# Optimization experiments

Hardware: AMD Instinct MI355X
Metric: run time of the kernel (lower is better)

## Reference

```python
"""Hybrid decoder trunk (2 layers) with Hymba-style parallel head groups.

Each layer: RMSNorm -> ONE combined input projection whose columns are partitioned
among three causal token mixers running in parallel on the same normalised input:
  A) multi-head latent attention (low-rank compressed q and kv, decoupled rotary key),
  B) differential attention (two softmax maps per head, difference weights the values,
     learned lambda, per-head RMSNorm scaled by (1 - lambda_init)),
  C) sliding-window (128) grouped-query attention with learned per-head sinks, in banded
     128-position blocks.
Head-group outputs are concatenated and passed through ONE output projection, added to the
residual; then RMSNorm -> dense SwiGLU FFN -> residual. A single T5 relative-position bias
table (32 causal log buckets x heads of B and C) is shared by both layers. 16 learned meta
tokens are prepended (positions 0..15) in a leading 128-slot block (slots 16..127 are
masked padding), so real tokens start exactly on a block boundary; they are dropped at the end.

Inputs: x (BATCH, SEQ, D_MODEL) float32 plus parameters (see setup_inputs).
Output: (BATCH, SEQ, D_MODEL).
"""
import math
import jax, jax.numpy as jnp
from jax import lax

D_MODEL = 1024
BATCH = 4
SEQ = 8192
DEPTH = 2

N_META = 16
BLK = 128
META_BLK = BLK

MLA_HEADS = 6
MLA_Q_RANK = 256
MLA_KV_RANK = 128
MLA_NOPE = 64
MLA_ROPE = 32
MLA_V = 64
ROPE_THETA = 10000.0

DIFF_HEADS = 4
DIFF_QK = 32
DIFF_V = 2 * DIFF_QK

SWA_HEADS = 6
SWA_KV_HEADS = 2
SWA_HD = 64
WINDOW = 128

REL_BUCKETS = 32
REL_MAX_DIST = 128
N_BIAS_HEADS = DIFF_HEADS + SWA_HEADS

D_FF = -(-(8 * D_MODEL) // (3 * 256)) * 256
NEG_INF = -1e30

IN_WIDTHS = (MLA_Q_RANK, MLA_KV_RANK, MLA_ROPE,
             DIFF_HEADS * 2 * DIFF_QK, DIFF_HEADS * 2 * DIFF_QK, DIFF_HEADS * DIFF_V,
             SWA_HEADS * SWA_HD, SWA_KV_HEADS * SWA_HD, SWA_KV_HEADS * SWA_HD)
D_IN = sum(IN_WIDTHS)
IN_OFFSETS = tuple(sum(IN_WIDTHS[:i + 1]) for i in range(len(IN_WIDTHS) - 1))
D_MIX = MLA_HEADS * MLA_V + DIFF_HEADS * DIFF_V + SWA_HEADS * SWA_HD


def rms_norm(x, g, eps=1e-6):
    xf = x.astype(jnp.float32)
    y = xf * lax.rsqrt(jnp.mean(xf * xf, axis=-1, keepdims=True) + eps)
    return (y * g.astype(jnp.float32)).astype(x.dtype)


def rotate(x, cos, sin):
    x1, x2 = jnp.split(x, 2, axis=-1)
    return jnp.concatenate([x1 * cos - x2 * sin, x2 * cos + x1 * sin], axis=-1)


def t5_bucket(q_pos, k_pos):
    """Causal T5 bucket of distance n = q_pos - k_pos >= 0."""
    n = jnp.maximum(q_pos - k_pos, 0)
    max_exact = REL_BUCKETS // 2
    nf = jnp.maximum(n, max_exact).astype(jnp.float32)
    large = max_exact + (jnp.log(nf / max_exact) / math.log(REL_MAX_DIST / max_exact)
                         * (REL_BUCKETS - max_exact)).astype(jnp.int32)
    large = jnp.minimum(large, REL_BUCKETS - 1)
    return jnp.where(n < max_exact, n, large)


def masked_softmax(logits, mask):
    z = jnp.where(mask, logits.astype(jnp.float32), NEG_INF)
    return jax.nn.softmax(z, axis=-1)


def mla_mixer(c_q, c_kv, k_rope, q_norm, w_qb, kv_norm, w_kvb, cos, sin, idx, valid):
    B, L, _ = c_q.shape
    q = (rms_norm(c_q, q_norm) @ w_qb).reshape(B, L, MLA_HEADS, MLA_NOPE + MLA_ROPE)
    q_nope = q[..., :MLA_NOPE]
    q_rot = rotate(q[..., MLA_NOPE:], cos[None, :, None], sin[None, :, None])
    kv = (rms_norm(c_kv, kv_norm) @ w_kvb).reshape(B, L, MLA_HEADS, MLA_NOPE + MLA_V)
    k_nope, v = kv[..., :MLA_NOPE], kv[..., MLA_NOPE:]
    k_rot = rotate(k_rope, cos[None], sin[None])
    scale = (MLA_NOPE + MLA_ROPE) ** -0.5

    def one_block(i):
        s = i * BLK
        qn = lax.dynamic_slice_in_dim(q_nope, s, BLK, axis=1)
        qr = lax.dynamic_slice_in_dim(q_rot, s, BLK, axis=1)
        logits = (jnp.einsum('bqhd,bkhd->bhqk', qn, k_nope)
                  + jnp.einsum('bqhd,bkd->bhqk', qr, k_rot)) * scale
        q_idx = s + jnp.arange(BLK)
        mask = (idx[None, :] <= q_idx[:, None]) & valid[None, :]
        p = masked_softmax(logits, mask).astype(v.dtype)
        return jnp.einsum('bhqk,bkhd->bqhd', p, v)

    out = lax.map(one_block, jnp.arange(L // BLK))
    return out.transpose(1, 0, 2, 3, 4).reshape(B, L, MLA_HEADS * MLA_V)


def diff_mixer(q, k, v, lam_p, sub_g, lam_init, bias_tab, pos, idx, valid):
    B, L, _ = q.shape
    q = q.reshape(B, L, DIFF_HEADS, 2, DIFF_QK)
    k = k.reshape(B, L, DIFF_HEADS, 2, DIFF_QK)
    v = v.reshape(B, L, DIFF_HEADS, DIFF_V)
    lp = lam_p.astype(jnp.float32)
    lam = jnp.exp(jnp.sum(lp[0] * lp[1])) - jnp.exp(jnp.sum(lp[2] * lp[3])) + lam_init
    scale = DIFF_QK ** -0.5

    def one_block(i):
        s = i * BLK
        qb = lax.dynamic_slice_in_dim(q, s, BLK, axis=1)
        q_idx = s + jnp.arange(BLK)
        q_pos = lax.dynamic_slice_in_dim(pos, s, BLK)
        bias = bias_tab[t5_bucket(q_pos[:, None], pos[None, :])]
        bias = bias.transpose(2, 0, 1).astype(jnp.float32)
        logits = jnp.einsum('bqhcd,bkhcd->bchqk', qb, k).astype(jnp.float32) * scale + bias[None, None]
        mask = (idx[None, :] <= q_idx[:, None]) & valid[None, :]
        p = masked_softmax(logits, mask)
        attn = (p[:, 0] - lam * p[:, 1]).astype(v.dtype)
        return jnp.einsum('bhqk,bkhd->bqhd', attn, v)

    out = lax.map(one_block, jnp.arange(L // BLK))
    out = out.transpose(1, 0, 2, 3, 4).reshape(B, L, DIFF_HEADS, DIFF_V)
    out = rms_norm(out, sub_g) * (1.0 - lam_init)
    return out.reshape(B, L, DIFF_HEADS * DIFF_V)


def swa_mixer(q, k, v, sinks, bias_tab, pos, real):
    B, L, _ = q.shape
    nb = L // BLK
    G, R = SWA_KV_HEADS, SWA_HEADS // SWA_KV_HEADS
    qb = q.reshape(B, nb, BLK, G, R, SWA_HD)
    kb = k.reshape(B, nb, BLK, G, SWA_HD)
    vb = v.reshape(B, nb, BLK, G, SWA_HD)

    def band(t, meta):
        prev = jnp.concatenate([t[:, :1], t[:, :-1]], axis=1)
        meta_b = jnp.broadcast_to(meta[:, None], (B, nb) + meta.shape[1:])
        return jnp.concatenate([meta_b, prev, t], axis=2)

    keys = band(kb, k.reshape(B, L, G, SWA_HD)[:, :N_META])
    vals = band(vb, v.reshape(B, L, G, SWA_HD)[:, :N_META])
    K = N_META + 2 * BLK
    blk = jnp.arange(nb)
    ar = jnp.arange(BLK)
    q_idx = blk[:, None] * BLK + ar[None, :]
    prev_idx = jnp.maximum(blk - 1, 0)[:, None] * BLK + ar[None, :]
    k_idx = jnp.concatenate([jnp.broadcast_to(jnp.arange(N_META), (nb, N_META)), prev_idx, q_idx], axis=1)
    in_band = jnp.arange(K) >= N_META
    q_pos, k_pos = pos[q_idx], pos[k_idx]
    causal = k_idx[:, None, :] <= q_idx[:, :, None]
    window_ok = (q_pos[:, :, None] - k_pos[:, None, :]) < WINDOW
    mask = causal & jnp.where(in_band[None, None, :], real[k_idx][:, None, :] & window_ok, True)
    bias = bias_tab[t5_bucket(q_pos[:, :, None], k_pos[:, None, :])]
    bias = bias.transpose(0, 3, 1, 2).reshape(nb, G, R, BLK, K).astype(jnp.float32)
    logits = jnp.einsum('bnqgrd,bnkgd->bngrqk', qb, keys).astype(jnp.float32) * (SWA_HD ** -0.5) + bias[None]
    logits = jnp.where(mask[None, :, None, None], logits, NEG_INF)
    sink = sinks.astype(jnp.float32).reshape(G, R)[None, None, :, :, None, None]
    m = jnp.maximum(jnp.max(logits, axis=-1, keepdims=True), sink)
    p = jnp.exp(logits - m)
    p = p / (jnp.sum(p, axis=-1, keepdims=True) + jnp.exp(sink - m))
    out = jnp.einsum('bngrqk,bnkgd->bnqgrd', p.astype(v.dtype), vals)
    return out.reshape(B, L, SWA_HEADS * SWA_HD)


def setup_inputs(seed: int = 0) -> dict:
    key = jax.random.key(seed)
    ks = jax.random.split(key, 20)
    n = jax.random.normal
    f32 = jnp.float32
    return {
        "x": n(ks[0], (BATCH, SEQ, D_MODEL), f32),
        "meta_tokens": n(ks[1], (N_META, D_MODEL), f32),
        "rel_bias": 0.5 * n(ks[2], (REL_BUCKETS, N_BIAS_HEADS), f32),
        "attn_norm": 1.0 + 0.02 * n(ks[3], (DEPTH, D_MODEL), f32),
        "w_in": n(ks[4], (DEPTH, D_MODEL, D_IN), f32) * D_MODEL ** -0.5,
        "mla_q_norm": 1.0 + 0.02 * n(ks[5], (DEPTH, MLA_Q_RANK), f32),
        "mla_w_qb": n(ks[6], (DEPTH, MLA_Q_RANK, MLA_HEADS * (MLA_NOPE + MLA_ROPE)), f32) * MLA_Q_RANK ** -0.5,
        "mla_kv_norm": 1.0 + 0.02 * n(ks[7], (DEPTH, MLA_KV_RANK), f32),
        "mla_w_kvb": n(ks[8], (DEPTH, MLA_KV_RANK, MLA_HEADS * (MLA_NOPE + MLA_V)), f32) * MLA_KV_RANK ** -0.5,
        "diff_lambda": 0.1 * n(ks[9], (DEPTH, 4, DIFF_QK), f32),
        "diff_subln": 1.0 + 0.02 * n(ks[10], (DEPTH, DIFF_V), f32),
        "swa_sinks": n(ks[11], (DEPTH, SWA_HEADS), f32),
        "w_out": n(ks[12], (DEPTH, D_MIX, D_MODEL), f32) * D_MIX ** -0.5,
        "ffn_norm": 1.0 + 0.02 * n(ks[13], (DEPTH, D_MODEL), f32),
        "w_gate": n(ks[14], (DEPTH, D_MODEL, D_FF), f32) * D_MODEL ** -0.5,
        "w_up": n(ks[15], (DEPTH, D_MODEL, D_FF), f32) * D_MODEL ** -0.5,
        "w_down": n(ks[16], (DEPTH, D_FF, D_MODEL), f32) * D_FF ** -0.5,
        "final_norm": 1.0 + 0.02 * n(ks[17], (D_MODEL,), f32),
    }


def reference(x, meta_tokens, rel_bias, attn_norm, w_in, mla_q_norm, mla_w_qb, mla_kv_norm, mla_w_kvb,
              diff_lambda, diff_subln, swa_sinks, w_out, ffn_norm, w_gate, w_up, w_down, final_norm):
    B = x.shape[0]
    meta = jnp.broadcast_to(meta_tokens.astype(x.dtype)[None], (B, N_META, D_MODEL))
    pad = jnp.zeros((B, META_BLK - N_META, D_MODEL), x.dtype)
    h = jnp.concatenate([meta, pad, x], axis=1)
    L = h.shape[1]
    idx = jnp.arange(L)
    real = idx >= META_BLK
    valid = real | (idx < N_META)
    pos = jnp.where(real, idx - META_BLK + N_META, jnp.minimum(idx, N_META - 1))
    inv_freq = ROPE_THETA ** (-jnp.arange(0, MLA_ROPE, 2, dtype=jnp.float32) / MLA_ROPE)
    ang = pos.astype(jnp.float32)[:, None] * inv_freq[None, :]
    cos, sin = jnp.cos(ang).astype(x.dtype), jnp.sin(ang).astype(x.dtype)
    bias_b, bias_c = rel_bias[:, :DIFF_HEADS], rel_bias[:, DIFF_HEADS:]

    for l in range(DEPTH):
        hn = rms_norm(h, attn_norm[l])
        proj = hn @ w_in[l]
        c_q, c_kv, k_rope, dq, dk, dv, sq, sk, sv = jnp.split(proj, IN_OFFSETS, axis=-1)
        y_a = mla_mixer(c_q, c_kv, k_rope, mla_q_norm[l], mla_w_qb[l], mla_kv_norm[l], mla_w_kvb[l],
                        cos, sin, idx, valid)
        lam_init = 0.8 - 0.6 * math.exp(-0.3 * l)
        y_b = diff_mixer(dq, dk, dv, diff_lambda[l], diff_subln[l], lam_init, bias_b, pos, idx, valid)
        y_c = swa_mixer(sq, sk, sv, swa_sinks[l], bias_c, pos, real)
        h = h + jnp.concatenate([y_a, y_b, y_c], axis=-1) @ w_out[l]
        hn = rms_norm(h, ffn_norm[l])
        h = h + (jax.nn.silu(hn @ w_gate[l]) * (hn @ w_up[l])) @ w_down[l]

    h = rms_norm(h, final_norm)
    return h[:, META_BLK:]
```

## Files before the change

### kernel.hip

```cpp
#include <hip/hip_runtime.h>
#include <hip/hip_cooperative_groups.h>
#include <cstdio>
#include <cstdint>
namespace cg = cooperative_groups;

typedef unsigned short bf16_t;
typedef short bf16x8 __attribute__((ext_vector_type(8)));
typedef float f32x4 __attribute__((ext_vector_type(4)));
typedef float f32x16 __attribute__((ext_vector_type(16)));
typedef unsigned u32x2 __attribute__((ext_vector_type(2)));
typedef unsigned u32x4 __attribute__((ext_vector_type(4)));
#define LAS __attribute__((address_space(3)))
typedef LAS unsigned char* ldsp_t;

constexpr int DM = 1024, SEQ = 8192, E = 8256  , NREAL = 32768, ROWS = 33024  ;
constexpr int DFF = 2816, N_IN = 2048, N_GU = 5632;
constexpr float LOG2E = 1.4426950408889634f;
constexpr float QSC_A = 0.10206207261596575f * LOG2E;
constexpr float QSC_D = 0.17677669529663687f * LOG2E;
constexpr float QSC_S = 0.125f * LOG2E;
constexpr float NEG = -1e30f;

constexpr size_t WS_CTL = 0;
constexpr size_t WS_ROPE = 4096;
// ... 157 lines not shown
#pragma unroll
        for (int j = 0; j < 4; ++j) { const float2 cs = rp[j]; o0[j] = v0[j] * cs.x - v1[j] * cs.y; o1[j] = v1[j] * cs.x + v0[j] * cs.y; }
#pragma unroll
        for (int h = 0; h < 6; ++h) { bf16_t* q = ka + ((size_t)(b * 6 + h) * E + e) * 96 + 64 + fq * 4; store4bf(q, o0); store4bf(q + 16, o1); }
      }
      return;
    }
    if (!ok) return;
    if (c32 < 768) { const int cc = c32 - 512, h = cc >> 6; bf16_t* p = qd + ((size_t)(b * 4 + h) * E + e) * 64 + (cc & 63) + fq * 4; store4bf(p, v0 * QSC_D); store4bf(p + 16, v1 * QSC_D); }
    else if (c32 < 1024) { const int cc = c32 - 768, h = cc >> 6; bf16_t* p = kd + ((size_t)(b * 4 + h) * E + e) * 64 + (cc & 63) + fq * 4; store4bf(p, v0); store4bf(p + 16, v1); }
    else if (c32 < 1280) { const int cc = c32 - 1024, h = cc >> 6; bf16_t* p = vtd + ((size_t)(b * 4 + h) * 64 + (cc & 63) + fq * 4) * E + e;
#pragma unroll
      for (int j = 0; j < 4; ++j) { p[(size_t)j * E] = f2bf(v0[j]); p[(size_t)(j + 16) * E] = f2bf(v1[j]); } }
    else if (c32 < 1664) { const int cc = c32 - 1280, h = cc >> 6; bf16_t* p = qs + ((size_t)(b * 6 + h) * E + e) * 64 + (cc & 63) + fq * 4; store4bf(p, v0 * QSC_S); store4bf(p + 16, v1 * QSC_S); }
    else if (c32 < 1792) { const int cc = c32 - 1664, g = cc >> 6; bf16_t* p = ks + ((size_t)(b * 2 + g) * E + e) * 64 + (cc & 63) + fq * 4; store4bf(p, v0); store4bf(p + 16, v1); }
    else if (c32 < 1920) { const int cc = c32 - 1792, g = cc >> 6; bf16_t* p = vts + ((size_t)(b * 2 + g) * 64 + (cc & 63) + fq * 4) * E + e;
#pragma unroll
      for (int j = 0; j < 4; ++j) { p[(size_t)j * E] = f2bf(v0[j]); p[(size_t)(j + 16) * E] = f2bf(v1[j]); } }
  }
  __device__ __forceinline__ void operator()(int row, int cb, int fq, f32x4 a, f32x4 b, f32x4 c, f32x4 d) const { group(row, cb, fq, a, b); group(row, cb + 128, fq, c, d); }
};

struct EpiUp {
  bf16_t *qa, *ka, *vta; const float2* rope; int brow;
  __device__ __forceinline__ void group(int row, int c32, int fq, f32x4 v0, f32x4 v1) const {
    int b, e; if (!row_be(row, b, e)) return;
    const float rs = ((LAS const float*)(lds_raw + RS_OFF))[row - brow];
    if (c32 < 768) {
      if (c32 >= 576) return;
      const int h = c32 / 96, part = (c32 - h * 96) >> 5; const float sc = rs * QSC_A;
      bf16_t* p = qa + ((size_t)(b * 6 + h) * E + e) * 96 + part * 32 + fq * 4;
      if (part < 2) { store4bf(p, v0 * sc); store4bf(p + 16, v1 * sc); }
      else { const float2* rp = rope + pos_of_e(e) * 16 + fq * 4; f32x4 o0, o1;
#pragma unroll
        for (int j = 0; j < 4; ++j) { const float2 cs = rp[j]; o0[j] = (v0[j] * cs.x - v1[j] * cs.y) * sc; o1[j] = (v1[j] * cs.x + v0[j] * cs.y) * sc; }
        store4bf(p, o0); store4bf(p + 16, o1); }
    } else {
      const int cc = c32 - 768, h = cc >> 7, part = (cc & 127) >> 5;
      if (part < 2) { bf16_t* p = ka + ((size_t)(b * 6 + h) * E + e) * 96 + part * 32 + fq * 4; store4bf(p, v0 * rs); store4bf(p + 16, v1 * rs); }
      else { bf16_t* p = vta + ((size_t)(b * 6 + h) * 64 + (part - 2) * 32 + fq * 4) * E + e;
#pragma unroll
        for (int j = 0; j < 4; ++j) { p[(size_t)j * E] = f2bf(v0[j] * rs); p[(size_t)(j + 16) * E] = f2bf(v1[j] * rs); } }
    }
  }
  __device__ __forceinline__ void operator()(int row, int cb, int fq, f32x4 a, f32x4 b, f32x4 c, f32x4 d) const { group(row, cb, fq, a, b); group(row, cb + 128, fq, c, d); }
};

struct EpiResid {
  float* H;
  __device__ __forceinline__ void operator()(int row, int cb, int fq, f32x4 a, f32x4 b, f32x4 c, f32x4 d) const {
    float* p = H + (size_t)row * DM + cb + fq * 4;
    f32x4* p0 = (f32x4*)p; f32x4* p1 = (f32x4*)(p + 16); f32x4* p2 = (f32x4*)(p + 128); f32x4* p3 = (f32x4*)(p + 144);
    const f32x4 h0 = *p0, h1 = *p1, h2 = *p2, h3 = *p3;
    *p0 = h0 + a; *p1 = h1 + b; *p2 = h2 + c; *p3 = h3 + d;
  }
};

__device__ __forceinline__ float silu_mul(float g, float u) { return g * __builtin_amdgcn_rcpf(1.0f + __builtin_amdgcn_exp2f(-g * LOG2E)) * u; }
struct EpiGU {
  bf16_t* act;
  __device__ __forceinline__ void operator()(int row, int cb, int fq, f32x4 g0, f32x4 g1, f32x4 u0, f32x4 u1) const {
    bf16_t* p = act + (size_t)row * DFF + (cb >> 8) * 128 + (cb & 255) + fq * 4; f32x4 o0, o1;
#pragma unroll
    for (int j = 0; j < 4; ++j) { o0[j] = silu_mul(g0[j], u0[j]); o1[j] = silu_mul(g1[j], u1[j]); }
    store4bf(p, o0); store4bf(p + 16, o1);
  }
};

template <class Epi>
__device__ __forceinline__ void gemm_phase(const bf16_t* A, int lda, const bf16_t* Bt, int ldb, int M, int N, int K, Epi& epi) {
  const int nM = M / BM, nN = N / BM;
  for (int i = 0;; ++i) {
    int pm, pn; if (!tile_order(nM, nN, (long)i * gridDim.x + blockIdx.x, pm, pn)) break;
    gemm_tile(A, lda, Bt, ldb, K, pm * BM, pn * BM, epi);
  }
}

__device__ __forceinline__ void up_phase(const bf16_t* cqkv, const bf16_t* wqb, const bf16_t* wkvb, EpiUp& epi) {
  const int tid = ltid(), wid = tid >> 6, lane = tid & 63;
  for (int i = 0;; ++i) {
    int pm, pn; if (!tile_order(ROWS / BM, 6, (long)i * gridDim.x + blockIdx.x, pm, pn)) break;
    const int brow = pm * BM; const bool isq = pn < 3;
    LAS float* rsb = (LAS float*)(lds_raw + RS_OFF);
    for (int rr = 0; rr < 32; ++rr) {
      const int row = brow + wid * 32 + rr; float ss;
      if (isq) { const u32x2 w = *(const u32x2*)(cqkv + (size_t)row * 512 + lane * 4);
        const float a = bf2f(w.x & 0xffff), b = bf2f(w.x >> 16), c = bf2f(w.y & 0xffff), d = bf2f(w.y >> 16); ss = a * a + b * b + c * c + d * d; }
      else { const unsigned w = *(const unsigned*)(cqkv + (size_t)row * 512 + 256 + lane * 2); const float a = bf2f(w & 0xffff), b = bf2f(w >> 16); ss = a * a + b * b; }
      ss = wave_sum(ss);
      if (lane == 0) rsb[wid * 32 + rr] = rsqrtf(ss * (isq ? 1.0f / 256.0f : 1.0f / 128.0f) + 1e-6f);
    }
    epi.brow = brow;
    if (isq) gemm_tile(cqkv, 512, wqb, 256, 256, brow, pn * BM, epi);
    else {
      struct Shift { EpiUp* e; __device__ __forceinline__ void operator()(int row, int cb, int fq, f32x4 a, f32x4 b, f32x4 c, f32x4 d) const { (*e)(row, cb + 768, fq, a, b, c, d); } } sh{&epi};
      gemm_tile(cqkv + 256, 512, wkvb, 256, 256, brow, (pn - 3) * BM, sh);
    }
  }
}

__device__ __forceinline__ void norm_phase(const float* H, const float* g, bf16_t* HN) {
  const int lane = ltid() & 63, gw = blockIdx.x * 8 + (ltid() >> 6), nw = gridDim.x * 8;
  f32x4 gv[4];
#pragma unroll
  for (int i = 0; i < 4; ++i) gv[i] = *(const f32x4*)(g + lane * 4 + 256 * i);
  for (int row = gw; row < ROWS; row += nw) {
    const float* p = H + (size_t)row * DM + lane * 4; f32x4 v[4]; float ss = 0.f;
#pragma unroll
    for (int i = 0; i < 4; ++i) { v[i] = *(const f32x4*)(p + 256 * i); ss += v[i][0] * v[i][0] + v[i][1] * v[i][1] + v[i][2] * v[i][2] + v[i][3] * v[i][3]; }
    ss = wave_sum(ss); const float rs = rsqrtf(ss * (1.0f / 1024.0f) + 1e-6f);
    bf16_t* q = HN + (size_t)row * DM + lane * 4;
#pragma unroll
    for (int i = 0; i < 4; ++i) store4bf(q + 256 * i, v[i] * rs * gv[i]);
  }
}
__device__ __forceinline__ void init_phase(const float* x, const float* meta, const float* g, float* H, bf16_t* HN) {
  const int lane = ltid() & 63, gw = blockIdx.x * 8 + (ltid() >> 6), nw = gridDim.x * 8;
  f32x4 gv[4];
#pragma unroll
  for (int i = 0; i < 4; ++i) gv[i] = *(const f32x4*)(g + lane * 4 + 256 * i);
  for (int row = gw; row < ROWS; row += nw) {
    const float* p = row < NREAL ? x + (size_t)row * DM : meta + (size_t)((row - NREAL) & 15) * DM; const bool live = row < NREAL + 64;
    p += lane * 4; f32x4 v[4]; float ss = 0.f;
#pragma unroll
    for (int i = 0; i < 4; ++i) { v[i] = live ? *(const f32x4*)(p + 256 * i) : (f32x4){0.f, 0.f, 0.f, 0.f}; ss += v[i][0] * v[i][0] + v[i][1] * v[i][1] + v[i][2] * v[i][2] + v[i][3] * v[i][3]; }
    ss = wave_sum(ss); const float rs = rsqrtf(ss * (1.0f / 1024.0f) + 1e-6f);
    float* hq = H + (size_t)row * DM + lane * 4; bf16_t* q = HN + (size_t)row * DM + lane * 4;
#pragma unroll
    for (int i = 0; i < 4; ++i) { *(f32x4*)(hq + 256 * i) = v[i]; store4bf(q + 256 * i, v[i] * rs * gv[i]); }
// ... 28 lines not shown
        v[j] = *(const f32x4*)(W + (size_t)(k0 + k) * N + n0 + n4 * 4); if (gain) v[j] *= gain[k0 + k]; } }
#pragma unroll
    for (int j = 0; j < 4; ++j) if (t0 + j < tot) {
#pragma unroll
      for (int q = 0; q < 4; ++q) tile[j * 2080 + (n4 * 4 + q) * 65 + k] = v[j][q]; }
    __syncthreads();
#pragma unroll
    for (int h2 = 0; h2 < 2; ++h2) { const int j = (tid >> 8) + 2 * h2, t = t0 + j;
      if (t < tot) { const int k0 = (t % ntk) * 64, n0 = (t / ntk) * 32, n = (tid & 255) >> 3, kc = tid & 7; LAS const float* s = tile + j * 2080 + n * 65 + kc * 8; u32x4 w;
        w.x = cvt_pk_bf16(s[0], s[1]); w.y = cvt_pk_bf16(s[2], s[3]); w.z = cvt_pk_bf16(s[4], s[5]); w.w = cvt_pk_bf16(s[6], s[7]);
        *(u32x4*)(Wt + (size_t)rowmap(mapid, n0 + n) * ldo + k0 + kc * 8) = w; } }
    __syncthreads();
  }
}
__device__ __forceinline__ void zero_rows(bf16_t* p, int rows, int rowelems, int ld) {
  const int cpr = rowelems / 8, tot = rows * cpr;
  for (int i = blockIdx.x * 512 + ltid(); i < tot; i += gridDim.x * 512) { const int r = i / cpr, c = i % cpr; *(u32x4*)(p + (size_t)r * ld + c * 8) = (u32x4){0u, 0u, 0u, 0u}; }
}

__device__ __forceinline__ void prologue(const Params& P) {
  unsigned char* ws = P.ws; const int tid = ltid();
  if (blockIdx.x == 0 && tid < 64) {
    unsigned* ctl = (unsigned*)(ws + WS_CTL);
    if (tid < 8) ctl[tid] = 0u;
#pragma unroll
    for (int l = 0; l < 2; ++l) {
      const float* lp = P.dlam + l * 128; float v = tid < 32 ? lp[tid] * lp[32 + tid] : lp[64 + tid - 32] * lp[96 + tid - 32];
      v += __shfl_xor(v, 16); v += __shfl_xor(v, 8); v += __shfl_xor(v, 4); v += __shfl_xor(v, 2); v += __shfl_xor(v, 1);
      const float s01 = __shfl(v, 0), s23 = __shfl(v, 32); const float li = l == 0 ? 0.2f : 0.35550906f;
      if (tid == 0) ((float*)ctl)[8 + l] = __expf(s01) - __expf(s23) + li;
    }
  }
  { float2* rope = (float2*)(ws + WS_ROPE);
    for (int i = blockIdx.x * 512 + tid; i < 8208 * 16; i += gridDim.x * 512) { const float ang = (float)(i >> 4) * INVF[i & 15]; float s, c; sincosf(ang, &s, &c); rope[i] = make_float2(c, s); } }
  for (int l = 0; l < 2; ++l) {
    bf16_t* win = (bf16_t*)(ws + WS_WIN) + (size_t)l * N_IN * 1024; bf16_t* wqb = (bf16_t*)(ws + WS_WQB) + (size_t)l * 768 * 256; bf16_t* wkvb = (bf16_t*)(ws + WS_WKVB) + (size_t)l * 768 * 256;
    wt_job(P.w_in + (size_t)l * 1024 * 1824, 1024, 1824, win, 1024, 1, nullptr, 0);
    wt_job(P.w_gate + (size_t)l * 1024 * DFF, 1024, DFF, (bf16_t*)(ws + WS_WGU) + (size_t)l * N_GU * 1024, 1024, 2, nullptr, 144);
    wt_job(P.w_up + (size_t)l * 1024 * DFF, 1024, DFF, (bf16_t*)(ws + WS_WGU) + (size_t)l * N_GU * 1024, 1024, 3, nullptr, 16);
    wt_job(P.w_down + (size_t)l * DFF * 1024, DFF, 1024, (bf16_t*)(ws + WS_WDN) + (size_t)l * 1024 * DFF, DFF, 0, nullptr, 144);
    wt_job(P.w_out + (size_t)l * 1024 * 1024, 1024, 1024, (bf16_t*)(ws + WS_WOUT) + (size_t)l * 1024 * 1024, 1024, 0, nullptr, 16);
    wt_job(P.w_qb + (size_t)l * 256 * 576, 256, 576, wqb, 256, 0, P.q_norm + l * 256, 16);
    wt_job(P.w_kvb + (size_t)l * 128 * 768, 128, 768, wkvb, 256, 0, P.kv_norm + l * 128, 88);
    zero_rows(win + 416 * 1024, 96, 1024, 1024); zero_rows(win + 1920 * 1024, 128, 1024, 1024);
    zero_rows(wqb + 576 * 256, 192, 256, 256); zero_rows(wkvb + 128, 768, 128, 256);
  }
  zero_rows((bf16_t*)(ws + WS_KA) + 16 * 96, 24, 48 * 96, E * 96); zero_rows((bf16_t*)(ws + WS_VTA) + 16, 24 * 64, 48, E);
// ... 86 lines not shown
  const int tid = ltid(), w = __builtin_amdgcn_readfirstlane(tid >> 6), lane = tid & 63, r = lane & 31, hh = lane >> 5;
  const ldsp_t lds = (ldsp_t)lds_raw;
  LAS float* tab = (LAS float*)(lds + 2 * KBUF + 2 * VBUF);
  const bf16_t *qp, *kp, *vp; int bcol = 0;
  if (MODE == 0) { qp = (const bf16_t*)(ws + WS_QA) + (size_t)(b * 6 + h) * E * 96; kp = (const bf16_t*)(ws + WS_KA) + (size_t)(b * 6 + h) * E * 96; vp = (const bf16_t*)(ws + WS_VTA) + (size_t)(b * 6 + h) * 64 * E; }
  else if (MODE == 1) { qp = (const bf16_t*)(ws + WS_QD) + (size_t)(b * 4 + h) * E * 64 + map * 32; kp = (const bf16_t*)(ws + WS_KD) + (size_t)(b * 4 + h) * E * 64 + map * 32; vp = (const bf16_t*)(ws + WS_VTD) + (size_t)(b * 4 + h) * 64 * E; bcol = h; }
  else { const int g = h / 3; qp = (const bf16_t*)(ws + WS_QS) + (size_t)(b * 6 + h) * E * 64; kp = (const bf16_t*)(ws + WS_KS) + (size_t)(b * 2 + g) * E * 64; vp = (const bf16_t*)(ws + WS_VTS) + (size_t)(b * 2 + g) * 64 * E; bcol = 4 + h; }
  const bool meta = qb < 0;
  const int eq0 = meta ? 0 : 64 + 256 * qb + 32 * w, e_q = eq0 + r;
  const bool active = !meta || w == 0, qvalid = !meta || (w == 0 && r < 16);
  const int posq = pos_of_e(e_q);
  if (MODE != 0) { if (tid < 129) tab[tid] = P.rel_bias[T5B[tid] * 10 + bcol] * LOG2E; }
  bf16x8 qf[NST];
#pragma unroll
  for (int s = 0; s < NST; ++s) qf[s] = qvalid ? *(const bf16x8*)(qp + (size_t)e_q * KLD + s * 16 + hh * 8) : (bf16x8){0, 0, 0, 0, 0, 0, 0, 0};
  int tstart = 1, ntl;
  if (meta) ntl = 1; else if (MODE == 2) { tstart = max(1, 4 * qb - 1); ntl = 4 * qb + 6 - tstart; } else ntl = 4 * qb + 5;
  SM sa;
  sa.m = NEG; sa.l = 0.f;
#pragma unroll
  for (int i = 0; i < 16; ++i) { sa.o0[i] = 0.f; sa.o1[i] = 0.f; }
  if (MODE == 2) { sa.m = P.sinks[layer * 6 + h] * LOG2E; sa.l = hh == 0 ? 1.f : 0.f; }
  float cfar = 0.f; if (MODE == 1) cfar = P.rel_bias[31 * 10 + bcol] * LOG2E;
  u32x4 stK[NLK], stV;
  auto issueK = [&](int t) {
#pragma unroll
    for (int u = 0; u < NLK; ++u) { const int c = tid + 512 * u; if (c < NKC) { const int row = c / CPR, cc = c % CPR; stK[u] = *(const u32x4*)(kp + (size_t)(64 * t + row) * KLD + cc * 8); } }
  };
  auto issueV = [&](int t) { const int row = tid >> 3, cc = tid & 7; stV = *(const u32x4*)(vp + (size_t)row * E + 64 * t + cc * 8); };
  auto commitK = [&](int bufi) {
#pragma unroll
    for (int u = 0; u < NLK; ++u) { const int c = tid + 512 * u; if (c < NKC) { const int row = c / CPR, cc = c % CPR; *(LAS u32x4*)(lds + bufi * KBUF + row * KSTR + cc * 16) = stK[u]; } }
  };
  auto commitV = [&](int bufi) { const int row = tid >> 3, cc = tid & 7; *(LAS u32x4*)(lds + 2 * KBUF + bufi * VBUF + row * 144 + cc * 16) = stV; };
  auto tile_of = [&](int i) { return i == 0 ? 0 : tstart + i - 1; };
  auto skipf = [&](int t) { bool sk = !active; if (t > 0) { if (64 * t > eq0 + 31) sk = true; if (MODE == 2 && eq0 - (64 * t + 63) >= 128) sk = true; } return sk; };
  const int pr = (r & 0x13) | ((r & 4) << 1) | ((r & 8) >> 1);
  auto lookf = [&](int t) { return MODE != 0 && (t == 0 || MODE == 2 || (eq0 - (64 * t + 63) < 128)); };
  auto qk = [&](f32x16& s0, f32x16& s1, float& boff, int bufi, int t) {
    const ldsp_t kbuf = lds + bufi * KBUF;
    boff = sa.m > -1e29f ? sa.m : 0.f;
    const float init = ((MODE == 1 && !lookf(t)) ? cfar : 0.f) - boff;
#pragma unroll
    for (int q = 0; q < 16; ++q) { s0[q] = init; s1[q] = init; }
#pragma unroll
    for (int s = 0; s < NST; ++s) {
      const bf16x8 a0 = *(LAS const bf16x8*)(kbuf + pr * KSTR + s * 32 + hh * 16);
      const bf16x8 a1 = *(LAS const bf16x8*)(kbuf + (32 + pr) * KSTR + s * 32 + hh * 16);
      s0 = __builtin_amdgcn_mfma_f32_32x32x16_bf16(a0, qf[s], s0, 0, 0, 0);
      s1 = __builtin_amdgcn_mfma_f32_32x32x16_bf16(a1, qf[s], s1, 0, 0, 0);
    }
    __builtin_amdgcn_sched_group_barrier(0x100, 4, 0);
#pragma unroll
    for (int s = 0; s < NST - 2; ++s) { __builtin_amdgcn_sched_group_barrier(0x8, 2, 0); __builtin_amdgcn_sched_group_barrier(0x100, 2, 0); }
    __builtin_amdgcn_sched_group_barrier(0x8, 4, 0);
  };
  issueK(0); issueV(0); commitK(0); commitV(0);
  __syncthreads();
  f32x16 sA0, sA1; float bA = 0.f;
  float negv = NEG; asm volatile("" : "+v"(negv));
  for (int i = 0; i < ntl; ++i) {
    const int t = tile_of(i); const bool has1 = i + 1 < ntl;
    if (has1) { const int tn = tile_of(i + 1); issueK(tn); issueV(tn); }
    const bool sk = skipf(t);
    const bool need_mask = t == 0 || (64 * t + 63 > eq0) || (MODE == 2 && (eq0 + 31 - 64 * t >= 128));
    const bool lookup = lookf(t);
    const ldsp_t vbuf = lds + 2 * KBUF + (i & 1) * VBUF;
    if (!sk) {
      qk(sA0, sA1, bA, i & 1, t);
      if (MODE == 0) softmax_pv<MODE, false, 2>(sA0, sA1, sa, bA, vbuf, tab, t, e_q, posq, hh, r, need_mask, negv);
      else if (MODE == 2) softmax_pv<MODE, true, 2>(sA0, sA1, sa, bA, vbuf, tab, t, e_q, posq, hh, r, need_mask, negv);
      else if (need_mask) softmax_pv<MODE, true, 1>(sA0, sA1, sa, bA, vbuf, tab, t, e_q, posq, hh, r, true, negv);
      else if (lookup) softmax_pv<MODE, true, 0>(sA0, sA1, sa, bA, vbuf, tab, t, e_q, posq, hh, r, false, negv);
      else softmax_pv<MODE, false, 0>(sA0, sA1, sa, bA, vbuf, tab, t, e_q, posq, hh, r, false, negv);
    }
    if (has1) { commitK((i + 1) & 1); commitV((i + 1) & 1); }
    __syncthreads();
  }
  const float la = sa.l + __shfl_xor(sa.l, 32), ia = 1.0f / la;
  if (qvalid) {
    const int row = meta ? NREAL + 16 * b + e_q : b * SEQ + (e_q - 64);
    if (MODE == 1) {
      float* yp = (float*)(ws + WS_DTMP) + ((size_t)map * ROWS + row) * 256 + h * 64 + 4 * hh;
#pragma unroll
      for (int g = 0; g < 4; ++g) {
        *(f32x4*)(yp + 8 * g) = (f32x4){sa.o0[4 * g] * ia, sa.o0[4 * g + 1] * ia, sa.o0[4 * g + 2] * ia, sa.o0[4 * g + 3] * ia};
        *(f32x4*)(yp + 32 + 8 * g) = (f32x4){sa.o1[4 * g] * ia, sa.o1[4 * g + 1] * ia, sa.o1[4 * g + 2] * ia, sa.o1[4 * g + 3] * ia};
      }
    } else {
      const int ycol = MODE == 0 ? h * 64 : 640 + h * 64;
      bf16_t* yp = (bf16_t*)(ws + WS_HN) + (size_t)row * DM + ycol + 4 * hh;
#pragma unroll
      for (int g = 0; g < 4; ++g) {
        store4bf(yp + 8 * g, (f32x4){sa.o0[4 * g] * ia, sa.o0[4 * g + 1] * ia, sa.o0[4 * g + 2] * ia, sa.o0[4 * g + 3] * ia});
        store4bf(yp + 32 + 8 * g, (f32x4){sa.o1[4 * g] * ia, sa.o1[4 * g + 1] * ia, sa.o1[4 * g + 2] * ia, sa.o1[4 * g + 3] * ia});
      }
    }
  }
}

constexpr int N_BIG = 32 * 56, N_SWA = 32 * 24, N_META = 80, N_ITEMS = N_BIG + N_SWA + N_META;
__device__ __forceinline__ void attn_phase(const Params& P, int layer) {
  unsigned* ctr = (unsigned*)(P.ws + WS_CTL) + layer;
  LAS volatile int* slot = (LAS volatile int*)(lds_raw + SLOT_OFF);
  for (;;) {
    __syncthreads();
    if (ltid() == 0) *slot = (int)atomicAdd(ctr, 1u);
    __syncthreads();
    const int idx = __builtin_amdgcn_readfirstlane(*slot);
    if (idx >= N_ITEMS) break;
    if (idx < N_BIG) { const int qb = 31 - idx / 56, j = idx % 56;
      if (j < 32) { if (EN & 16) attn_item<1>(P, layer, j >> 3, (j >> 1) & 3, j & 1, qb); } else { if (EN & 8) attn_item<0>(P, layer, (j - 32) / 6, (j - 32) % 6, 0, qb); } }
    else if (idx < N_BIG + N_SWA) { const int j = idx - N_BIG, qb = j / 24, rem = j % 24; if (EN & 32) attn_item<2>(P, layer, rem / 6, rem % 6, 0, qb); }
    else { const int j = idx - N_BIG - N_SWA;
      if (j < 24) { if (EN & 8) attn_item<0>(P, layer, j / 6, j % 6, 0, -1); } else if (j < 56) { const int k = j - 24; if (EN & 16) attn_item<1>(P, layer, k >> 3, (k >> 1) & 3, k & 1, -1); } else { const int k = j - 56; if (EN & 32) attn_item<2>(P, layer, k / 6, k % 6, 0, -1); } }
  }
}

__device__ __forceinline__ void diff_combine(const Params& P, int layer) {
  const int lane = ltid() & 63, gw = blockIdx.x * 8 + (ltid() >> 6), nw = gridDim.x * 8;
  const float lam = ((const float*)(P.ws + WS_CTL))[8 + layer], li = layer == 0 ? 0.2f : 0.35550906f;
  const f32x4 g = *(const f32x4*)(P.subln + layer * 64 + (lane & 15) * 4);
  const float* d0 = (const float*)(P.ws + WS_DTMP); const float* d1 = d0 + (size_t)ROWS * 256;
  for (int row = gw; row < NREAL + 64; row += nw) {
    const f32x4 a = *(const f32x4*)(d0 + (size_t)row * 256 + lane * 4), b = *(const f32x4*)(d1 + (size_t)row * 256 + lane * 4);
    f32x4 y = a - b * lam;
    float ss = y[0] * y[0] + y[1] * y[1] + y[2] * y[2] + y[3] * y[3];
    ss += __shfl_xor(ss, 8); ss += __shfl_xor(ss, 4); ss += __shfl_xor(ss, 2); ss += __shfl_xor(ss, 1);
    const float rs = rsqrtf(ss * (1.0f / 64.0f) + 1e-6f) * (1.0f - li);
    store4bf((bf16_t*)(P.ws + WS_HN) + (size_t)row * DM + 384 + lane * 4, y * rs * g);
  }
}

__global__ void __launch_bounds__(512) mega(Params P) {
  cg::grid_group grid = cg::this_grid();
  unsigned char* ws = P.ws;
  if (EN & 1) prologue(P);
  grid.sync();
  float* H = (float*)(ws + WS_H); bf16_t* HN = (bf16_t*)(ws + WS_HN); bf16_t* CQKV = (bf16_t*)(ws + WS_CQKV);
  const float2* rope = (const float2*)(ws + WS_ROPE);
  for (int l = 0; l < 2; ++l) {
    if (l > 0) { norm_phase(H, P.attn_norm + l * DM, HN); grid.sync(); }
    { EpiIn e; e.cqkv = CQKV; e.ka = (bf16_t*)(ws + WS_KA); e.qd = (bf16_t*)(ws + WS_QD); e.kd = (bf16_t*)(ws + WS_KD); e.vtd = (bf16_t*)(ws + WS_VTD);
      e.qs = (bf16_t*)(ws + WS_QS); e.ks = (bf16_t*)(ws + WS_KS); e.vts = (bf16_t*)(ws + WS_VTS); e.rope = rope;
      if (EN & 2) gemm_phase(HN, DM, (const bf16_t*)(ws + WS_WIN) + (size_t)l * N_IN * 1024, 1024, ROWS, N_IN, 1024, e); }
    grid.sync();
    { EpiUp e; e.qa = (bf16_t*)(ws + WS_QA); e.ka = (bf16_t*)(ws + WS_KA); e.vta = (bf16_t*)(ws + WS_VTA); e.rope = rope; e.brow = 0;
      if (EN & 4) up_phase(CQKV, (const bf16_t*)(ws + WS_WQB) + (size_t)l * 768 * 256, (const bf16_t*)(ws + WS_WKVB) + (size_t)l * 768 * 256, e); }
    grid.sync();
    attn_phase(P, l);
    grid.sync();
    diff_combine(P, l);
    grid.sync();
    if (EN & 64) { EpiResid e; e.H = H; gemm_phase(HN, DM, (const bf16_t*)(ws + WS_WOUT) + (size_t)l * 1024 * 1024, 1024, ROWS, 1024, 1024, e); }
    grid.sync();
    norm_phase(H, P.ffn_norm + l * DM, HN);
    grid.sync();
    if (EN & 128) { EpiGU e; e.act = (bf16_t*)(ws + WS_ACT); gemm_phase(HN, DM, (const bf16_t*)(ws + WS_WGU) + (size_t)l * N_GU * 1024, 1024, ROWS, N_GU, 1024, e); }
    grid.sync();
    if (EN & 256) { EpiResid e; e.H = H; gemm_phase((const bf16_t*)(ws + WS_ACT), DFF, (const bf16_t*)(ws + WS_WDN) + (size_t)l * 1024 * DFF, DFF, ROWS, 1024, DFF, e); }
    grid.sync();
  }
  final_phase(H, P.final_norm, P.out);
}

extern "C" void kernel_launch(void* const* d_in, const int* in_sizes, int n_in, void* d_out, int out_size, void* d_ws, size_t ws_size, hipStream_t stream) {
  static int grid_blocks = 0;
  if (!grid_blocks) {
    int dev = 0, cus = 0, per_cu = 0;
    (void)hipGetDevice(&dev);
    (void)hipDeviceGetAttribute(&cus, hipDeviceAttributeMultiprocessorCount, dev);
    (void)hipFuncSetAttribute((const void*)mega, hipFuncAttributeMaxDynamicSharedMemorySize, LDS_BYTES);
    (void)hipOccupancyMaxActiveBlocksPerMultiprocessor(&per_cu, (const void*)mega, 512, LDS_BYTES);
    if (per_cu < 1) per_cu = 1;
    grid_blocks = cus * per_cu;
    if (ws_size < WS_END) { fprintf(stderr, "workspace too small: %zu < %zu\n", ws_size, (size_t)WS_END); }
  }
  Params p{};
  const float** pp = (const float**)&p;
  for (int i = 0; i < 18; ++i) pp[i] = (const float*)d_in[i];
  p.out = (float*)d_out; p.ws = (unsigned char*)d_ws;
  void* args[] = {&p};
  hipError_t e = hipLaunchCooperativeKernel((const void*)mega, dim3(grid_blocks), dim3(512), args, LDS_BYTES, stream);
// ... 3 lines not shown
```

Measured before the change: 4.771 ms.

## Handle meta rows with split-K mini GEMMs, reschedule attention, deepen K/V prefetch

The padded meta block rows (256 rows) are no longer run through full 256-row GEMM tiles. A separate split-K meta_gemm computes only the 64 real meta rows with per-wave partial sums reduced in LDS, and the main GEMMs and norms now cover NREAL rows. Attention work is reorganised into per-XCD queues that pair long and short causal query blocks for load balance, followed by a shared queue of short items. The attention loop also prefetches K/V three tiles ahead with two register stages instead of one tile ahead. This trades extra code, register pressure and some redundant clamped loads for less wasted padding work and better balance.

Result: faster. 4.489 ms (-5.9%).

```diff
diff --git a/kernel.hip b/kernel.hip
--- a/kernel.hip
+++ b/kernel.hip
@@ -203,10 +203,10 @@
 };
 
 struct EpiUp {
-  bf16_t *qa, *ka, *vta; const float2* rope; int brow;
+  bf16_t *qa, *ka, *vta; const float2* rope; int brow; float rs_direct; int use_direct;
   __device__ __forceinline__ void group(int row, int c32, int fq, f32x4 v0, f32x4 v1) const {
     int b, e; if (!row_be(row, b, e)) return;
-    const float rs = ((LAS const float*)(lds_raw + RS_OFF))[row - brow];
+    const float rs = use_direct ? rs_direct : ((LAS const float*)(lds_raw + RS_OFF))[row - brow];
     if (c32 < 768) {
       if (c32 >= 576) return;
       const int h = c32 / 96, part = (c32 - h * 96) >> 5; const float sc = rs * QSC_A;
@@ -248,8 +248,60 @@
   }
 };
 
+
+template <class E> struct ShiftEpi { E* e; int sh; __device__ __forceinline__ void operator()(int row, int cb, int fq, f32x4 a, f32x4 b, f32x4 c, f32x4 d) const { (*e)(row, cb + sh, fq, a, b, c, d); } };
+
+template <class Epi, class Pre>
+__device__ __forceinline__ void meta_gemm(const bf16_t* __restrict__ A, int lda, const bf16_t* __restrict__ Bt, int ldb, int N, int K, Epi& epi, Pre pre) {
+  const int tid = ltid(), wid = tid >> 6, lane = tid & 63, fr = lane & 15, fq = lane >> 4;
+  LAS float* part = (LAS float*)lds_raw;
+  const int nunits = N / 64, ks = K / 8;
+  for (int u = blockIdx.x; u < nunits; u += gridDim.x) {
+    const int cb = (u >> 2) * 256 + (u & 3) * 32;
+    f32x4 acc[2][2];
+#pragma unroll
+    for (int bj = 0; bj < 2; ++bj)
+#pragma unroll
+      for (int n = 0; n < 2; ++n) acc[bj][n] = (f32x4){0.f, 0.f, 0.f, 0.f};
+    const bf16_t* ap = A + (size_t)(NREAL + fr) * lda + wid * ks + fq * 8;
+    const bf16_t* bp = Bt + (size_t)(cb + fr) * ldb + wid * ks + fq * 8;
+#pragma unroll 4
+    for (int k0 = 0; k0 < ks; k0 += 32) {
+      const bf16x8 a = *(const bf16x8*)(ap + k0);
+#pragma unroll
+      for (int bj = 0; bj < 2; ++bj)
+#pragma unroll
+        for (int n = 0; n < 2; ++n) { const bf16x8 b = *(const bf16x8*)(bp + (size_t)(bj * 128 + n * 16) * ldb + k0); acc[bj][n] = __builtin_amdgcn_mfma_f32_16x16x32_bf16(b, a, acc[bj][n], 0, 0, 0); }
+    }
+#pragma unroll
+    for (int bj = 0; bj < 2; ++bj)
+#pragma unroll
+      for (int n = 0; n < 2; ++n)
+#pragma unroll
+        for (int j = 0; j < 4; ++j) part[(wid * 16 + (bj * 2 + n) * 4 + j) * 64 + lane] = acc[bj][n][j];
+    __syncthreads();
+    if (wid < 4) {
+      f32x4 v[2][2];
+#pragma unroll
+      for (int bj = 0; bj < 2; ++bj)
+#pragma unroll
+        for (int n = 0; n < 2; ++n)
+#pragma unroll
+          for (int j = 0; j < 4; ++j) { float s = 0.f;
+#pragma unroll
+            for (int w = 0; w < 8; ++w) s += part[(w * 16 + (bj * 2 + n) * 4 + j) * 64 + lane];
+            v[bj][n][j] = s; }
+      pre(fr, fq);
+      epi(NREAL + 16 * wid + fr, cb, fq, v[0][0], v[0][1], v[1][0], v[1][1]);
+    }
+    __syncthreads();
+  }
+}
+struct NoPre { __device__ __forceinline__ void operator()(int, int) const {} };
+
 template <class Epi>
 __device__ __forceinline__ void gemm_phase(const bf16_t* A, int lda, const bf16_t* Bt, int ldb, int M, int N, int K, Epi& epi) {
+  meta_gemm(A, lda, Bt, ldb, N, K, epi, NoPre());
   const int nM = M / BM, nN = N / BM;
   for (int i = 0;; ++i) {
     int pm, pn; if (!tile_order(nM, nN, (long)i * gridDim.x + blockIdx.x, pm, pn)) break;
@@ -259,8 +311,27 @@
 
 __device__ __forceinline__ void up_phase(const bf16_t* cqkv, const bf16_t* wqb, const bf16_t* wkvb, EpiUp& epi) {
   const int tid = ltid(), wid = tid >> 6, lane = tid & 63;
+  {
+    epi.use_direct = 1;
+    auto preq = [&](int fr, int fq) { const bf16_t* p = cqkv + (size_t)(NREAL + fr) * 512 + fq * 64; float ss = 0.f;
+#pragma unroll
+      for (int c = 0; c < 8; ++c) { const u32x4 w = *(const u32x4*)(p + c * 8);
+#pragma unroll
+        for (int q = 0; q < 4; ++q) { const float a = bf2f(w[q] & 0xffff), b = bf2f(w[q] >> 16); ss += a * a + b * b; } }
+      ss += __shfl_xor(ss, 16); ss += __shfl_xor(ss, 32); epi.rs_direct = rsqrtf(ss * (1.0f / 256.0f) + 1e-6f); };
+    auto prekv = [&](int fr, int fq) { const bf16_t* p = cqkv + (size_t)(NREAL + fr) * 512 + 256 + fq * 32; float ss = 0.f;
+#pragma unroll
+      for (int c = 0; c < 4; ++c) { const u32x4 w = *(const u32x4*)(p + c * 8);
+#pragma unroll
+        for (int q = 0; q < 4; ++q) { const float a = bf2f(w[q] & 0xffff), b = bf2f(w[q] >> 16); ss += a * a + b * b; } }
+      ss += __shfl_xor(ss, 16); ss += __shfl_xor(ss, 32); epi.rs_direct = rsqrtf(ss * (1.0f / 128.0f) + 1e-6f); };
+    meta_gemm(cqkv, 512, wqb, 256, 768, 256, epi, preq);
+    ShiftEpi<EpiUp> sh{&epi, 768};
+    meta_gemm(cqkv + 256, 512, wkvb, 256, 768, 256, sh, prekv);
+    epi.use_direct = 0;
+  }
   for (int i = 0;; ++i) {
-    int pm, pn; if (!tile_order(ROWS / BM, 6, (long)i * gridDim.x + blockIdx.x, pm, pn)) break;
+    int pm, pn; if (!tile_order(NREAL / BM, 6, (long)i * gridDim.x + blockIdx.x, pm, pn)) break;
     const int brow = pm * BM; const bool isq = pn < 3;
     LAS float* rsb = (LAS float*)(lds_raw + RS_OFF);
     for (int rr = 0; rr < 32; ++rr) {
@@ -285,7 +356,7 @@
   f32x4 gv[4];
 #pragma unroll
   for (int i = 0; i < 4; ++i) gv[i] = *(const f32x4*)(g + lane * 4 + 256 * i);
-  for (int row = gw; row < ROWS; row += nw) {
+  for (int row = gw; row < NREAL + 64; row += nw) {
     const float* p = H + (size_t)row * DM + lane * 4; f32x4 v[4]; float ss = 0.f;
 #pragma unroll
     for (int i = 0; i < 4; ++i) { v[i] = *(const f32x4*)(p + 256 * i); ss += v[i][0] * v[i][0] + v[i][1] * v[i][1] + v[i][2] * v[i][2] + v[i][3] * v[i][3]; }
@@ -360,7 +431,7 @@
   unsigned char* ws = P.ws; const int tid = ltid();
   if (blockIdx.x == 0 && tid < 64) {
     unsigned* ctl = (unsigned*)(ws + WS_CTL);
-    if (tid < 8) ctl[tid] = 0u;
+    if (tid < 8 || (tid >= 16 && tid < 48)) ctl[tid] = 0u;
 #pragma unroll
     for (int l = 0; l < 2; ++l) {
       const float* lp = P.dlam + l * 128; float v = tid < 32 ? lp[tid] * lp[32 + tid] : lp[64 + tid - 32] * lp[96 + tid - 32];
@@ -493,17 +564,20 @@
   for (int i = 0; i < 16; ++i) { sa.o0[i] = 0.f; sa.o1[i] = 0.f; }
   if (MODE == 2) { sa.m = P.sinks[layer * 6 + h] * LOG2E; sa.l = hh == 0 ? 1.f : 0.f; }
   float cfar = 0.f; if (MODE == 1) cfar = P.rel_bias[31 * 10 + bcol] * LOG2E;
-  u32x4 stK[NLK], stV;
-  auto issueK = [&](int t) {
-#pragma unroll
-    for (int u = 0; u < NLK; ++u) { const int c = tid + 512 * u; if (c < NKC) { const int row = c / CPR, cc = c % CPR; stK[u] = *(const u32x4*)(kp + (size_t)(64 * t + row) * KLD + cc * 8); } }
+  struct Stage { u32x4 k[NLK], v; };
+  Stage stX, stY;
+  auto issue = [&](Stage& st, int t) {
+#pragma unroll
+    for (int u = 0; u < NLK; ++u) { int c = tid + 512 * u; if (c >= NKC) c -= (NKC % 512 == 0 ? 512 : NKC % 512);
+      const int row = c / CPR, cc = c % CPR; st.k[u] = *(const u32x4*)(kp + (size_t)(64 * t + row) * KLD + cc * 8); }
+    { const int row = tid >> 3, cc = tid & 7; st.v = *(const u32x4*)(vp + (size_t)row * E + 64 * t + cc * 8); }
   };
-  auto issueV = [&](int t) { const int row = tid >> 3, cc = tid & 7; stV = *(const u32x4*)(vp + (size_t)row * E + 64 * t + cc * 8); };
-  auto commitK = [&](int bufi) {
-#pragma unroll
-    for (int u = 0; u < NLK; ++u) { const int c = tid + 512 * u; if (c < NKC) { const int row = c / CPR, cc = c % CPR; *(LAS u32x4*)(lds + bufi * KBUF + row * KSTR + cc * 16) = stK[u]; } }
+  auto commit = [&](const Stage& st, int bufi) {
+#pragma unroll
+    for (int u = 0; u < NLK; ++u) { int c = tid + 512 * u; if (c >= NKC) c -= (NKC % 512 == 0 ? 512 : NKC % 512);
+      const int row = c / CPR, cc = c % CPR; *(LAS u32x4*)(lds + bufi * KBUF + row * KSTR + cc * 16) = st.k[u]; }
+    { const int row = tid >> 3, cc = tid & 7; *(LAS u32x4*)(lds + 2 * KBUF + bufi * VBUF + row * 144 + cc * 16) = st.v; }
   };
-  auto commitV = [&](int bufi) { const int row = tid >> 3, cc = tid & 7; *(LAS u32x4*)(lds + 2 * KBUF + bufi * VBUF + row * 144 + cc * 16) = stV; };
   auto tile_of = [&](int i) { return i == 0 ? 0 : tstart + i - 1; };
   auto skipf = [&](int t) { bool sk = !active; if (t > 0) { if (64 * t > eq0 + 31) sk = true; if (MODE == 2 && eq0 - (64 * t + 63) >= 128) sk = true; } return sk; };
   const int pr = (r & 0x13) | ((r & 4) << 1) | ((r & 8) >> 1);
@@ -526,28 +600,36 @@
     for (int s = 0; s < NST - 2; ++s) { __builtin_amdgcn_sched_group_barrier(0x8, 2, 0); __builtin_amdgcn_sched_group_barrier(0x100, 2, 0); }
     __builtin_amdgcn_sched_group_barrier(0x8, 4, 0);
   };
-  issueK(0); issueV(0); commitK(0); commitV(0);
+  const int ntp = (ntl + 1) & ~1;
+  auto tile_cl = [&](int i) { return tile_of(min(i, ntl - 1)); };
+  issue(stX, 0); commit(stX, 0);
+  issue(stY, tile_cl(1));
+  issue(stX, tile_cl(2));
   __syncthreads();
   f32x16 sA0, sA1; float bA = 0.f;
   float negv = NEG; asm volatile("" : "+v"(negv));
-  for (int i = 0; i < ntl; ++i) {
-    const int t = tile_of(i); const bool has1 = i + 1 < ntl;
-    if (has1) { const int tn = tile_of(i + 1); issueK(tn); issueV(tn); }
-    const bool sk = skipf(t);
-    const bool need_mask = t == 0 || (64 * t + 63 > eq0) || (MODE == 2 && (eq0 + 31 - 64 * t >= 128));
-    const bool lookup = lookf(t);
-    const ldsp_t vbuf = lds + 2 * KBUF + (i & 1) * VBUF;
-    if (!sk) {
-      qk(sA0, sA1, bA, i & 1, t);
-      if (MODE == 0) softmax_pv<MODE, false, 2>(sA0, sA1, sa, bA, vbuf, tab, t, e_q, posq, hh, r, need_mask, negv);
-      else if (MODE == 2) softmax_pv<MODE, true, 2>(sA0, sA1, sa, bA, vbuf, tab, t, e_q, posq, hh, r, need_mask, negv);
-      else if (need_mask) softmax_pv<MODE, true, 1>(sA0, sA1, sa, bA, vbuf, tab, t, e_q, posq, hh, r, true, negv);
-      else if (lookup) softmax_pv<MODE, true, 0>(sA0, sA1, sa, bA, vbuf, tab, t, e_q, posq, hh, r, false, negv);
-      else softmax_pv<MODE, false, 0>(sA0, sA1, sa, bA, vbuf, tab, t, e_q, posq, hh, r, false, negv);
-    }
-    if (has1) { commitK((i + 1) & 1); commitV((i + 1) & 1); }
-    __syncthreads();
-  }
+#define ATT_STEP(i, ST) { \
+    const int t = tile_cl(i); \
+    const bool sk = (i) >= ntl || skipf(t); \
+    const bool need_mask = t == 0 || (64 * t + 63 > eq0) || (MODE == 2 && (eq0 + 31 - 64 * t >= 128)); \
+    const bool lookup = lookf(t); \
+    const ldsp_t vbuf = lds + 2 * KBUF + ((i) & 1) * VBUF; \
+    if (!sk) { \
+      qk(sA0, sA1, bA, (i) & 1, t); \
+      if (MODE == 0) softmax_pv<MODE, false, 2>(sA0, sA1, sa, bA, vbuf, tab, t, e_q, posq, hh, r, need_mask, negv); \
+      else if (MODE == 2) softmax_pv<MODE, true, 2>(sA0, sA1, sa, bA, vbuf, tab, t, e_q, posq, hh, r, need_mask, negv); \
+      else if (need_mask) softmax_pv<MODE, true, 1>(sA0, sA1, sa, bA, vbuf, tab, t, e_q, posq, hh, r, true, negv); \
+      else if (lookup) softmax_pv<MODE, true, 0>(sA0, sA1, sa, bA, vbuf, tab, t, e_q, posq, hh, r, false, negv); \
+      else softmax_pv<MODE, false, 0>(sA0, sA1, sa, bA, vbuf, tab, t, e_q, posq, hh, r, false, negv); \
+    } \
+    commit(ST, ((i) + 1) & 1);            \
+    issue(ST, tile_cl((i) + 3)); \
+    __syncthreads(); }
+  for (int i = 0; i < ntp; i += 2) {
+    ATT_STEP(i, stY)
+    ATT_STEP(i + 1, stX)
+  }
+#undef ATT_STEP
   const float la = sa.l + __shfl_xor(sa.l, 32), ia = 1.0f / la;
   if (qvalid) {
     const int row = meta ? NREAL + 16 * b + e_q : b * SEQ + (e_q - 64);
@@ -570,21 +652,39 @@
   }
 }
 
-constexpr int N_BIG = 32 * 56, N_SWA = 32 * 24, N_META = 80, N_ITEMS = N_BIG + N_SWA + N_META;
+constexpr int N_PAIR = 7 * 16, N_SWA = 32 * 24, N_META = 80, N_SMALL = N_SWA + N_META;
+__device__ __forceinline__ void run_item(const Params& P, int layer, int type, int b, int h, int map, int qb) {
+  if (type == 0) { if (EN & 8) attn_item<0>(P, layer, b, h, 0, qb); }
+  else if (type == 1) { if (EN & 16) attn_item<1>(P, layer, b, h, map, qb); }
+  else { if (EN & 32) attn_item<2>(P, layer, b, h, 0, qb); }
+}
 __device__ __forceinline__ void attn_phase(const Params& P, int layer) {
-  unsigned* ctr = (unsigned*)(P.ws + WS_CTL) + layer;
+  unsigned* ctl = (unsigned*)(P.ws + WS_CTL);
   LAS volatile int* slot = (LAS volatile int*)(lds_raw + SLOT_OFF);
+  const int xcd = blockIdx.x & 7;
+  for (int probe = 0; probe < 8; ++probe) {
+    const int q = (xcd + probe) & 7;
+    for (;;) {
+      __syncthreads();
+      if (ltid() == 0) *slot = (int)atomicAdd(ctl + 16 + layer * 8 + q, 1u);
+      __syncthreads();
+      const int idx = __builtin_amdgcn_readfirstlane(*slot);
+      if (idx >= N_PAIR) break;
+      const int c = q + 8 * (idx >> 4), p = idx & 15;
+      int type, b, h, map;
+      if (c < 32) { type = 1; b = c >> 3; h = (c >> 1) & 3; map = c & 1; } else { type = 0; b = (c - 32) / 6; h = (c - 32) % 6; map = 0; }
+      for (int half = 0; half < 2; ++half) run_item(P, layer, type, b, h, map, half ? p : 31 - p);
+    }
+  }
   for (;;) {
     __syncthreads();
-    if (ltid() == 0) *slot = (int)atomicAdd(ctr, 1u);
+    if (ltid() == 0) *slot = (int)atomicAdd(ctl + 32 + layer, 1u);
     __syncthreads();
     const int idx = __builtin_amdgcn_readfirstlane(*slot);
-    if (idx >= N_ITEMS) break;
-    if (idx < N_BIG) { const int qb = 31 - idx / 56, j = idx % 56;
-      if (j < 32) { if (EN & 16) attn_item<1>(P, layer, j >> 3, (j >> 1) & 3, j & 1, qb); } else { if (EN & 8) attn_item<0>(P, layer, (j - 32) / 6, (j - 32) % 6, 0, qb); } }
-    else if (idx < N_BIG + N_SWA) { const int j = idx - N_BIG, qb = j / 24, rem = j % 24; if (EN & 32) attn_item<2>(P, layer, rem / 6, rem % 6, 0, qb); }
-    else { const int j = idx - N_BIG - N_SWA;
-      if (j < 24) { if (EN & 8) attn_item<0>(P, layer, j / 6, j % 6, 0, -1); } else if (j < 56) { const int k = j - 24; if (EN & 16) attn_item<1>(P, layer, k >> 3, (k >> 1) & 3, k & 1, -1); } else { const int k = j - 56; if (EN & 32) attn_item<2>(P, layer, k / 6, k % 6, 0, -1); } }
+    if (idx >= N_SMALL) break;
+    if (idx < N_SWA) { const int qb = idx / 24, rem = idx % 24; run_item(P, layer, 2, rem / 6, rem % 6, 0, qb); }
+    else { const int j = idx - N_SWA;
+      if (j < 24) run_item(P, layer, 0, j / 6, j % 6, 0, -1); else if (j < 56) { const int k = j - 24; run_item(P, layer, 1, k >> 3, (k >> 1) & 3, k & 1, -1); } else { const int k = j - 56; run_item(P, layer, 2, k / 6, k % 6, 0, -1); } }
   }
 }
 
@@ -614,22 +714,22 @@
     if (l > 0) { norm_phase(H, P.attn_norm + l * DM, HN); grid.sync(); }
     { EpiIn e; e.cqkv = CQKV; e.ka = (bf16_t*)(ws + WS_KA); e.qd = (bf16_t*)(ws + WS_QD); e.kd = (bf16_t*)(ws + WS_KD); e.vtd = (bf16_t*)(ws + WS_VTD);
       e.qs = (bf16_t*)(ws + WS_QS); e.ks = (bf16_t*)(ws + WS_KS); e.vts = (bf16_t*)(ws + WS_VTS); e.rope = rope;
-      if (EN & 2) gemm_phase(HN, DM, (const bf16_t*)(ws + WS_WIN) + (size_t)l * N_IN * 1024, 1024, ROWS, N_IN, 1024, e); }
+      if (EN & 2) gemm_phase(HN, DM, (const bf16_t*)(ws + WS_WIN) + (size_t)l * N_IN * 1024, 1024, NREAL, N_IN, 1024, e); }
     grid.sync();
-    { EpiUp e; e.qa = (bf16_t*)(ws + WS_QA); e.ka = (bf16_t*)(ws + WS_KA); e.vta = (bf16_t*)(ws + WS_VTA); e.rope = rope; e.brow = 0;
+    { EpiUp e; e.qa = (bf16_t*)(ws + WS_QA); e.ka = (bf16_t*)(ws + WS_KA); e.vta = (bf16_t*)(ws + WS_VTA); e.rope = rope; e.brow = 0; e.rs_direct = 0.f; e.use_direct = 0;
       if (EN & 4) up_phase(CQKV, (const bf16_t*)(ws + WS_WQB) + (size_t)l * 768 * 256, (const bf16_t*)(ws + WS_WKVB) + (size_t)l * 768 * 256, e); }
     grid.sync();
     attn_phase(P, l);
     grid.sync();
     diff_combine(P, l);
     grid.sync();
-    if (EN & 64) { EpiResid e; e.H = H; gemm_phase(HN, DM, (const bf16_t*)(ws + WS_WOUT) + (size_t)l * 1024 * 1024, 1024, ROWS, 1024, 1024, e); }
+    if (EN & 64) { EpiResid e; e.H = H; gemm_phase(HN, DM, (const bf16_t*)(ws + WS_WOUT) + (size_t)l * 1024 * 1024, 1024, NREAL, 1024, 1024, e); }
     grid.sync();
     norm_phase(H, P.ffn_norm + l * DM, HN);
     grid.sync();
-    if (EN & 128) { EpiGU e; e.act = (bf16_t*)(ws + WS_ACT); gemm_phase(HN, DM, (const bf16_t*)(ws + WS_WGU) + (size_t)l * N_GU * 1024, 1024, ROWS, N_GU, 1024, e); }
+    if (EN & 128) { EpiGU e; e.act = (bf16_t*)(ws + WS_ACT); gemm_phase(HN, DM, (const bf16_t*)(ws + WS_WGU) + (size_t)l * N_GU * 1024, 1024, NREAL, N_GU, 1024, e); }
     grid.sync();
-    if (EN & 256) { EpiResid e; e.H = H; gemm_phase((const bf16_t*)(ws + WS_ACT), DFF, (const bf16_t*)(ws + WS_WDN) + (size_t)l * 1024 * DFF, DFF, ROWS, 1024, DFF, e); }
+    if (EN & 256) { EpiResid e; e.H = H; gemm_phase((const bf16_t*)(ws + WS_ACT), DFF, (const bf16_t*)(ws + WS_WDN) + (size_t)l * 1024 * DFF, DFF, NREAL, 1024, DFF, e); }
     grid.sync();
   }
   final_phase(H, P.final_norm, P.out);
```
